# Kernel tuning notes

Measured on AMD Instinct MI355X. Metric: run time of the kernel, lower is better.

The kernel has to match this reference:

```python
"""Hybrid decoder block: parallel retention + sliding-window GQA-with-sinks mixers, then squared-ReLU MLP.

Inputs:
  x             (BATCH, SEQ, D_MODEL) float32 residual stream
  per-layer weights stacked on a leading DEPTH axis (see setup_inputs)
Output:
  (BATCH, SEQ, D_MODEL) float32

Per layer (sandwich RMSNorm around both sub-layers):
  h = RMSNorm_pre(x)
  [q_r, k_r, v_r, g_r, q_s, k_s, v_s, gate_r, gate_s] = h @ W_in   (one combined projection)
  y_r = (swish(g_r) * GroupNorm(Retention_chunkwise(q_r, k_r, v_r))) @ W_ret_out
  y_s = SWA_GQA_sinks_ALiBi(q_s, k_s, v_s) @ W_swa_out
  x  += RMSNorm_post((sigmoid(gate_r) * y_r + sigmoid(gate_s) * y_s) @ W_out)
  x  += RMSNorm_post(relu(RMSNorm_pre(x) @ W_up)^2 @ W_down)
"""
import jax, jax.numpy as jnp
from jax import lax
import numpy as np

D_MODEL = 1024
BATCH = 4
SEQ = 8192
DEPTH = 1

RET_HEADS = 4
RET_DK = 128
RET_DV = 256
RET_CHUNK = 128
SWA_HEADS = 8
SWA_KV_HEADS = 2
SWA_DH = 64
WINDOW = 128
D_FF = 4 * D_MODEL
EPS = 1e-6

RET_QK = RET_HEADS * RET_DK
RET_V = RET_HEADS * RET_DV
SWA_Q = SWA_HEADS * SWA_DH
SWA_KV = SWA_KV_HEADS * SWA_DH
IN_SPLITS = (RET_QK, RET_QK, RET_V, RET_V, SWA_Q, SWA_KV, SWA_KV, D_MODEL, D_MODEL)
D_IN = sum(IN_SPLITS)
SPLIT_IDX = tuple(int(i) for i in np.cumsum(IN_SPLITS)[:-1])


def rmsnorm(x, g):
    xf = x.astype(jnp.float32)
    y = xf * lax.rsqrt(jnp.mean(xf * xf, axis=-1, keepdims=True) + EPS)
    return (y * g.astype(jnp.float32)).astype(x.dtype)


def retention_chunkwise(q, k, v):
    """q,k: (B,T,H,dk), v: (B,T,H,dv) -> per-head group-normed retention (B,T,H,dv), float32."""
    B, T, H, dk = q.shape
    dv = v.shape[-1]
    C = RET_CHUNK
    N = T // C
    f32 = jnp.float32
    log_gamma = jnp.log(1.0 - jnp.exp2(-5.0 - jnp.arange(H, dtype=f32)))
    q = q.astype(f32).reshape(B, N, C, H, dk)
    k = k.astype(f32).reshape(B, N, C, H, dk) * (dk ** -0.5)
    v = v.astype(f32).reshape(B, N, C, H, dv)
    pos = jnp.arange(C, dtype=f32)
    diff = pos[:, None] - pos[None, :]
    causal = diff >= 0
    decay = jnp.where(causal[None], jnp.exp(log_gamma[:, None, None] * jnp.where(causal, diff, 0.0)[None]), 0.0)
    qk = jnp.einsum('bnihd,bnjhd->bnhij', q, k) * decay[None, None]
    o_inner = jnp.einsum('bnhij,bnjhe->bnihe', qk, v)
    k_dec = k * jnp.exp(log_gamma[None, :] * (C - 1.0 - pos)[:, None])[None, None, :, :, None]
    kv = jnp.einsum('bnjhd,bnjhe->nbhde', k_dec, v)
    chunk_decay = jnp.exp(log_gamma * C)[None, :, None, None]

    def step(s, kv_n):
        return chunk_decay * s + kv_n, s

    _, s_prev = lax.scan(step, jnp.zeros((B, H, dk, dv), f32), kv)
    q_dec = q * jnp.exp(log_gamma[None, :] * (pos + 1.0)[:, None])[None, None, :, :, None]
    o_cross = jnp.einsum('bnihd,nbhde->bnihe', q_dec, s_prev)
    o = (o_inner + o_cross).reshape(B, T, H, dv)
    mu = jnp.mean(o, axis=-1, keepdims=True)
    var = jnp.mean(jnp.square(o - mu), axis=-1, keepdims=True)
    return (o - mu) * lax.rsqrt(var + EPS)


def swa_gqa_sinks(q, k, v, sinks):
    """q: (B,T,Hq,dh), k,v: (B,T,G,dh), sinks: (Hq,) -> (B,T,Hq*dh) float32.
    Causal window of WINDOW keys (t-WINDOW < s <= t), ALiBi penalty, per-head sink logit in the denominator."""
    B, T, Hq, dh = q.shape
    G = k.shape[2]
    R = Hq // G
    W = WINDOW
    N = T // W
    f32 = jnp.float32
    qb = q.reshape(B, N, W, G, R, dh)
    kb = k.reshape(B, N, W, G, dh)
    vb = v.reshape(B, N, W, G, dh)
    pad = ((0, 0), (1, 0), (0, 0), (0, 0), (0, 0))
    kk = jnp.concatenate([jnp.pad(kb, pad)[:, :-1], kb], axis=2)
    vv = jnp.concatenate([jnp.pad(vb, pad)[:, :-1], vb], axis=2)
    s = jnp.einsum('bnigrd,bnjgd->bgrnij', qb, kk).astype(f32) * (dh ** -0.5)
    qpos = jnp.arange(W)[:, None] + W
    kpos = jnp.arange(2 * W)[None, :]
    dist = qpos - kpos
    valid = (dist >= 0) & (dist < W)
    blk_valid = valid[None] & ((jnp.arange(N)[:, None, None] > 0) | (kpos >= W)[None])
    slopes = jnp.exp2(-8.0 / Hq * jnp.arange(1, Hq + 1, dtype=f32)).reshape(G, R)
    s = s - slopes[None, :, :, None, None, None] * dist.astype(f32)[None, None, None, None]
    s = jnp.where(blk_valid[None, None, None], s, -jnp.inf)
    sink = sinks.astype(f32).reshape(G, R)[None, :, :, None, None, None]
    m = jnp.maximum(jnp.max(s, axis=-1, keepdims=True), sink)
    p = jnp.exp(s - m)
    p = p / (jnp.sum(p, axis=-1, keepdims=True) + jnp.exp(sink - m))
    out = jnp.einsum('bgrnij,bnjgd->bnigrd', p, vv.astype(f32))
    return out.reshape(B, T, Hq * dh)


def setup_inputs(seed: int = 0) -> dict:
    key = jax.random.key(seed)
    ks = jax.random.split(key, 13)
    f32 = jnp.float32

    def dense(k, fan_in, fan_out):
        return jax.random.normal(k, (DEPTH, fan_in, fan_out), f32) * (fan_in ** -0.5)

    def gain(k):
        return 1.0 + 0.02 * jax.random.normal(k, (DEPTH, D_MODEL), f32)

    return {
        "x": jax.random.normal(ks[0], (BATCH, SEQ, D_MODEL), f32),
        "pre_mix_norm": gain(ks[1]),
        "w_in": dense(ks[2], D_MODEL, D_IN),
        "w_ret_out": dense(ks[3], RET_V, D_MODEL),
        "w_swa_out": dense(ks[4], SWA_Q, D_MODEL),
        "w_out": dense(ks[5], D_MODEL, D_MODEL),
        "sinks": 0.5 * jax.random.normal(ks[6], (DEPTH, SWA_HEADS), f32),
        "post_mix_norm": gain(ks[7]),
        "pre_mlp_norm": gain(ks[8]),
        "w_up": dense(ks[9], D_MODEL, D_FF),
        "w_down": dense(ks[10], D_FF, D_MODEL),
        "post_mlp_norm": gain(ks[11]),
    }


def reference(x, pre_mix_norm, w_in, w_ret_out, w_swa_out, w_out, sinks, post_mix_norm, pre_mlp_norm, w_up, w_down, post_mlp_norm):
    B, T, _ = x.shape
    dt = x.dtype
    for l in range(DEPTH):
        h = rmsnorm(x, pre_mix_norm[l])
        proj = h @ w_in[l]
        q_r, k_r, v_r, g_r, q_s, k_s, v_s, gate_r, gate_s = jnp.split(proj, SPLIT_IDX, axis=-1)
        ret = retention_chunkwise(q_r.reshape(B, T, RET_HEADS, RET_DK),
                                  k_r.reshape(B, T, RET_HEADS, RET_DK),
                                  v_r.reshape(B, T, RET_HEADS, RET_DV)).reshape(B, T, RET_V)
        ret = (jax.nn.silu(g_r.astype(jnp.float32)) * ret).astype(dt)
        y_r = ret @ w_ret_out[l]
        swa = swa_gqa_sinks(q_s.reshape(B, T, SWA_HEADS, SWA_DH),
                            k_s.reshape(B, T, SWA_KV_HEADS, SWA_DH),
                            v_s.reshape(B, T, SWA_KV_HEADS, SWA_DH),
                            sinks[l]).astype(dt)
        y_s = swa @ w_swa_out[l]
        merged = jax.nn.sigmoid(gate_r) * y_r + jax.nn.sigmoid(gate_s) * y_s
        x = x + rmsnorm(merged @ w_out[l], post_mix_norm[l])
        h = rmsnorm(x, pre_mlp_norm[l])
        u = jnp.square(jax.nn.relu(h @ w_up[l]))
        x = x + rmsnorm(u @ w_down[l], post_mlp_norm[l])
    return x
```

## Files before the change

### kernel.hip

```cpp
#include <hip/hip_runtime.h>
#include <hip/hip_cooperative_groups.h>
#include <cstdio>
#include <cstdint>
namespace cg = cooperative_groups;

constexpr int M = 32768, D = 1024, DIN = 5888, FF = 4096, SEQ = 8192;
constexpr float EPS = 1e-6f;
constexpr size_t MiB = 1u << 20;
constexpr size_t OFF_WIN = 1 * MiB, OFF_WR = 13 * MiB, OFF_WS = 15 * MiB, OFF_WO = 16 * MiB, OFF_WUP = 18 * MiB, OFF_WDN = 26 * MiB;
constexpr size_t OFF_QR = 40 * MiB, OFF_KR = 72 * MiB, OFF_VR = 104 * MiB, OFF_GR = 168 * MiB, OFF_QS = 232 * MiB, OFF_KVS = 264 * MiB,
                 OFF_GTR = 280 * MiB, OFF_GTS = 344 * MiB, OFF_ST = 408 * MiB;
constexpr size_t OFF_T = 40 * MiB, OFF_MG = 104 * MiB, OFF_Z = 168 * MiB, OFF_H2 = 40 * MiB, OFF_U = 104 * MiB, OFF_DD = 360 * MiB, WS_NEED = 488 * MiB;
constexpr size_t OUT_SWA = 64 * MiB;
namespace pg8 {
#define PG8_LAS __attribute__((address_space(3)))
typedef unsigned short bf16_t;
typedef short bf16x8 __attribute__((ext_vector_type(8)));
typedef float f32x4 __attribute__((ext_vector_type(4)));
typedef unsigned u32x4 __attribute__((ext_vector_type(4)));
constexpr int BM = 256, BK = 64, HALF = 128, HTB = HALF * BK * 2  , STAGE_BYTES = 8 * HTB, NXCD = 8, WGM = 8;

__host__ __device__ __forceinline__ int lds_byte(int r, int c) { const int st = (r >> 4) * 2 + (c >> 5), rr = r & 15, cc = c & 31, ob = rr * 64 + cc * 2; return st * 1024 + (ob ^ (((ob >> 9) & 1) << 5)); }
__host__ __device__ __forceinline__ void stage_rc(int b, int& R, int& C) { const int st = b / 1024, sb = b % 1024, swz = sb ^ (((sb >> 9) & 1) << 5); R = (st >> 1) * 16 + swz / 64; C = (st & 1) * 32 + (swz % 64) / 2; }
__host__ __device__ __forceinline__ int perm32(int rho) { const int n = rho >> 4, i = rho & 15; return 8 * (i >> 2) + 4 * n + (i & 3); }
// ... 107 lines not shown
            for (int m = 0; m < 4; ++m) { const size_t ro = (size_t)(row0 + ai * HALF + m * 16) * 1024 + col0;
#pragma unroll
                for (int bj = 0; bj < 2; ++bj) { f32x4 s0, s1; ld8(GS_ + ro + bj * HALF, s0, s1); st8(O + ro + bj * HALF, acc[ai][bj][m][0] * s0, acc[ai][bj][m][1] * s1); } }
    }
};
struct OneUnit {
    StaticOrder base; int pass;
    __device__ bool next(int i, Unit& u) const { if (i != 0) return false; return base.next(pass, u); }
    __device__ __forceinline__ void a_ready(const Unit&) const {}
    __device__ __forceinline__ void done(const Unit&) const {}
};
struct RowSq {
    float* slots;
    unsigned* cnt;
    float eps;
    __device__ __forceinline__ void run(const f32x4 (&v)[2][2][4][2], const Unit& u, int wr, int wc, int fr, int fq, PG8_LAS unsigned char* lds, int wid, int lane) const {
        PG8_LAS float* P = (PG8_LAS float*)lds;
        PG8_LAS float* S = (PG8_LAS float*)(lds + 8192);
#pragma unroll
        for (int ai = 0; ai < 2; ++ai)
#pragma unroll
            for (int m = 0; m < 4; ++m) {
                float s = 0.f;
#pragma unroll
                for (int bj = 0; bj < 2; ++bj)
#pragma unroll
                    for (int n = 0; n < 2; ++n) { const f32x4 x = v[ai][bj][m][n]; s += (x[0] * x[0] + x[1] * x[1]) + (x[2] * x[2] + x[3] * x[3]); }
                s += __shfl_xor(s, 16); s += __shfl_xor(s, 32);
                if (fq == 0) P[(ai * HALF + wr * 64 + m * 16 + fr) * 4 + wc] = s;
            }
        asm volatile("s_waitcnt lgkmcnt(0)" ::: "memory"); __builtin_amdgcn_s_barrier(); asm volatile("" ::: "memory");
        const int row = wid * 32 + (lane & 31);
        if (lane < 32) {
            const float tot = (P[row * 4 + 0] + P[row * 4 + 1]) + (P[row * 4 + 2] + P[row * 4 + 3]);
            __hip_atomic_store(slots + (size_t)(u.pm * BM + row) * 4 + u.pn, tot, __ATOMIC_RELAXED, __HIP_MEMORY_SCOPE_AGENT);
        }
        asm volatile("s_waitcnt vmcnt(0)" ::: "memory");
        if (lane == 0) __hip_atomic_fetch_add(cnt + 64 * u.pm, 1u, __ATOMIC_RELAXED, __HIP_MEMORY_SCOPE_AGENT);
        if (wid == 0) {
            unsigned spins = 0;
            while ((unsigned)__builtin_amdgcn_readfirstlane(__hip_atomic_load(cnt + 64 * u.pm, __ATOMIC_RELAXED, __HIP_MEMORY_SCOPE_AGENT)) < 32u) {
                __builtin_amdgcn_s_sleep(2); if (++spins > (1u << 24)) break; }
            __builtin_amdgcn_fence(__ATOMIC_ACQUIRE, "agent");
        }
        asm volatile("s_waitcnt vmcnt(0) lgkmcnt(0)" ::: "memory"); __builtin_amdgcn_s_barrier(); asm volatile("" ::: "memory");
        if (lane < 32) {
            const float* sl = slots + (size_t)(u.pm * BM + row) * 4; float t = 0.f;
#pragma unroll
            for (int k = 0; k < 4; ++k) t += __hip_atomic_load(sl + k, __ATOMIC_RELAXED, __HIP_MEMORY_SCOPE_AGENT);
            S[row] = rsqrtf(t * (1.0f / 1024.0f) + eps);
        }
        asm volatile("s_waitcnt lgkmcnt(0)" ::: "memory"); __builtin_amdgcn_s_barrier(); asm volatile("" ::: "memory");
    }
};
struct EpiRmsResRms {
    static constexpr bool PERM = true, AFTER_DRAIN = true; static constexpr int MID_T = -1;
    const float* base; bf16_t* out; bf16_t* xn; const float* g1; const float* g2; RowSq st1, st2;
    __device__ __forceinline__ void fused(f32x4 (&acc)[2][2][4][2], const Unit& u, int wr, int wc, int fr, int fq, PG8_LAS unsigned char* lds, int wid, int lane) const {
        typedef unsigned u32x2v __attribute__((ext_vector_type(2)));
        const PG8_LAS float* S = (const PG8_LAS float*)(lds + 8192);
        const int col0 = u.pn * BM + wc * 32 + 8 * fq;
        st1.run(acc, u, wr, wc, fr, fq, lds, wid, lane);
#pragma unroll
        for (int ai = 0; ai < 2; ++ai)
#pragma unroll
            for (int m = 0; m < 4; ++m) { const int r = ai * HALF + wr * 64 + m * 16 + fr; const float sr = S[r]; const size_t off = (size_t)(u.pm * BM + r) * 1024 + col0;
#pragma unroll
                for (int bj = 0; bj < 2; ++bj)
#pragma unroll
                    for (int n = 0; n < 2; ++n) { const f32x4 bs = *(const f32x4*)(base + off + bj * HALF + n * 4); const f32x4 gv = *(const f32x4*)(g1 + col0 + bj * HALF + n * 4);
                        acc[ai][bj][m][n] = bs + acc[ai][bj][m][n] * sr * gv; }
                asm volatile("" : "+v"(acc[ai][0][m][0]), "+v"(acc[ai][0][m][1]), "+v"(acc[ai][1][m][0]), "+v"(acc[ai][1][m][1]));
                if (m & 1) asm volatile("" ::: "memory"); }
        st2.run(acc, u, wr, wc, fr, fq, lds, wid, lane);
#pragma unroll
        for (int ai = 0; ai < 2; ++ai)
#pragma unroll
            for (int m = 0; m < 4; ++m) { const int r = ai * HALF + wr * 64 + m * 16 + fr; const float sr = S[r]; const size_t off = (size_t)(u.pm * BM + r) * 1024 + col0;
#pragma unroll
                for (int bj = 0; bj < 2; ++bj) { const f32x4 xa = acc[ai][bj][m][0], xb = acc[ai][bj][m][1];
                    u32x4 w1; w1.x = cvt_pk_bf16(xa[0], xa[1]); w1.y = cvt_pk_bf16(xa[2], xa[3]); w1.z = cvt_pk_bf16(xb[0], xb[1]); w1.w = cvt_pk_bf16(xb[2], xb[3]); *(u32x4*)(out + off + bj * HALF) = w1;
                    const f32x4 ga = *(const f32x4*)(g2 + col0 + bj * HALF), gb = *(const f32x4*)(g2 + col0 + bj * HALF + 4); const f32x4 oa = xa * sr * ga, ob = xb * sr * gb;
                    u32x4 w; w.x = cvt_pk_bf16(oa[0], oa[1]); w.y = cvt_pk_bf16(oa[2], oa[3]); w.z = cvt_pk_bf16(ob[0], ob[1]); w.w = cvt_pk_bf16(ob[2], ob[3]); *(u32x4*)(xn + off + bj * HALF) = w; }
                asm volatile("" ::: "memory"); }
    }
};
struct EpiRmsRes {
    static constexpr bool PERM = true, AFTER_DRAIN = true; static constexpr int MID_T = -1;
    const bf16_t* base; float* out; const float* g1; RowSq st;
    __device__ __forceinline__ void fused(f32x4 (&acc)[2][2][4][2], const Unit& u, int wr, int wc, int fr, int fq, PG8_LAS unsigned char* lds, int wid, int lane) const {
        const PG8_LAS float* S = (const PG8_LAS float*)(lds + 8192);
        const int col0 = u.pn * BM + wc * 32 + 8 * fq;
        st.run(acc, u, wr, wc, fr, fq, lds, wid, lane);
#pragma unroll
        for (int ai = 0; ai < 2; ++ai)
#pragma unroll
            for (int m = 0; m < 4; ++m) { const int r = ai * HALF + wr * 64 + m * 16 + fr; const float sr = S[r]; const size_t off = (size_t)(u.pm * BM + r) * 1024 + col0;
#pragma unroll
                for (int bj = 0; bj < 2; ++bj) { f32x4 ba, bb; ld8(base + off + bj * HALF, ba, bb);
                    const f32x4 ga = *(const f32x4*)(g1 + col0 + bj * HALF), gb = *(const f32x4*)(g1 + col0 + bj * HALF + 4);
                    *(f32x4*)(out + off + bj * HALF) = ba + acc[ai][bj][m][0] * sr * ga; *(f32x4*)(out + off + bj * HALF + 4) = bb + acc[ai][bj][m][1] * sr * gb; }
                if (m & 1) asm volatile("" ::: "memory"); }
    }
};
template <class Epi, class Sched, bool ALIGN_EPI = false, bool SP2 = false>
__device__ __forceinline__ void gemm_phase(PG8_LAS unsigned char* lds, const Gemm g, const Sched& S, const Epi& E) {
    const int tid = threadIdx.x, wid = __builtin_amdgcn_readfirstlane(tid >> 6), lane = tid & 63, wr = wid >> 2, wc = wid & 3, fr = lane & 15, fq = lane >> 4;
    const int K = g.K, nt = K / BK;
    unsigned voffA[2], voffB[2];
#pragma unroll
    for (int i = 0; i < 2; ++i) { int R, C; stage_rc(tid * 16 + i * 8192, R, C); const int Rb = Epi::PERM ? ((R & ~31) + perm32(R & 31)) : R;
        voffA[i] = (unsigned)(R * K + C) * 2u; voffB[i] = (unsigned)(Rb * K + C) * 2u; }
    const size_t kstep = (size_t)(BK * 2);
    const size_t hstep = (size_t)HALF * K * 2;
    const size_t tstep = 2 * hstep;
    const unsigned ldsw = (unsigned)wid * 1024u;
    const int aoff = lds_byte(wr * 64 + fr, fq * 8), boff = lds_byte(wc * 32 + fr, fq * 8);
#define PG8_SA(b, h) (((b) * 2 + (h)) * HTB)
#define PG8_SB(b, h) ((4 + (b) * 2 + (h)) * HTB)
#define PG8_STAGE(bufoff, gbase, voff) do { _Pragma("unroll") for (int _i = 0; _i < 2; ++_i) \
        __builtin_amdgcn_global_load_lds((const unsigned*)((const char*)(gbase) + (voff)[_i]), (PG8_LAS unsigned*)(lds + (bufoff) + ldsw + _i * 8192), 16, 0, 0); } while (0)
#define PG8_LDA(dst, b, h) do { _Pragma("unroll") for (int m = 0; m < 4; ++m) _Pragma("unroll") for (int k = 0; k < 2; ++k) dst[m][k] = *(const PG8_LAS bf16x8*)(lds + PG8_SA(b, h) + aoff + m * 2048 + k * 1024); } while (0)
#define PG8_LDB(dst, b, h) do { _Pragma("unroll") for (int n = 0; n < 2; ++n) _Pragma("unroll") for (int k = 0; k < 2; ++k) dst[n][k] = *(const PG8_LAS bf16x8*)(lds + PG8_SB(b, h) + boff + n * 2048 + k * 1024); } while (0)
#define PG8_MMA(ai, bj, At, Bt) do { __builtin_amdgcn_s_setprio(1); _Pragma("unroll") for (int m = 0; m < 4; ++m) _Pragma("unroll") for (int n = 0; n < 2; ++n) _Pragma("unroll") for (int k = 0; k < 2; ++k) \
        acc[ai][bj][m][n] = __builtin_amdgcn_mfma_f32_16x16x32_bf16(Bt[n][k], At[m][k], acc[ai][bj][m][n], 0, 0, 0); __builtin_amdgcn_s_setprio(0); } while (0)
#define PG8_WAIT_V(n) asm volatile("s_waitcnt vmcnt(" #n ")" ::: "memory")
#define PG8_WAIT_L(n) asm volatile("s_waitcnt lgkmcnt(" #n ")" ::: "memory")
#define PG8_BAR __builtin_amdgcn_s_barrier()
#define PG8_SCHED __builtin_amdgcn_sched_barrier(0)
    Unit cur, nxt; int ui = 0;
    if (!S.next(0, cur)) return;
    f32x4 acc[2][2][4][2];
#pragma unroll
    for (int a = 0; a < 2; ++a)
#pragma unroll
        for (int b = 0; b < 2; ++b)
#pragma unroll
            for (int m = 0; m < 4; ++m)
#pragma unroll
                for (int n = 0; n < 2; ++n) acc[a][b][m][n] = (f32x4){0.f, 0.f, 0.f, 0.f};
    bf16x8 At[4][2], B0[2][2], B1[2][2];
    const char* cA = (const char*)g.A + (size_t)cur.pm * tstep; const char* cB = (const char*)g.Bt + (size_t)cur.pn * tstep;
    S.a_ready(cur);
    if constexpr (SP2) {
        PG8_STAGE(PG8_SB(0, 0), cB, voffB); PG8_STAGE(PG8_SB(0, 1), cB + hstep, voffB); PG8_STAGE(PG8_SA(0, 0), cA, voffA); PG8_STAGE(PG8_SA(0, 1), cA + hstep, voffA);
        if (wr == 1) PG8_BAR;
        PG8_WAIT_V(2); PG8_BAR;
        PG8_STAGE(PG8_SB(1, 0), cB + kstep, voffB); PG8_STAGE(PG8_SA(1, 0), cA + kstep, voffA); PG8_STAGE(PG8_SB(1, 1), cB + hstep + kstep, voffB);
        PG8_WAIT_V(6); PG8_BAR;
    } else {
        PG8_STAGE(PG8_SB(0, 0), cB, voffB); PG8_STAGE(PG8_SA(0, 0), cA, voffA); PG8_STAGE(PG8_SB(0, 1), cB + hstep, voffB); PG8_STAGE(PG8_SA(0, 1), cA + hstep, voffA);
        if (wr == 1) PG8_BAR;
        PG8_WAIT_V(4); PG8_BAR;
        PG8_STAGE(PG8_SB(1, 0), cB + kstep, voffB); PG8_STAGE(PG8_SA(1, 0), cA + kstep, voffA); PG8_STAGE(PG8_SB(1, 1), cB + hstep + kstep, voffB);
        PG8_WAIT_V(6); PG8_BAR;
// ... 110 lines not shown
struct XcdBarrier {
    unsigned* bar; unsigned x;
    volatile LAS unsigned* st;
};

__device__ __forceinline__ XcdBarrier xcd_barrier_post(unsigned* bar, volatile LAS unsigned* st) {
    XcdBarrier b; b.bar = bar; b.x = xb_xcc_id(); b.st = st;
    if (threadIdx.x == 0) (void)xb_add(&bar[XB_XCNT(b.x)], 1u);
    return b;
}
__device__ __forceinline__ void xcd_barrier_complete(unsigned* bar, unsigned x, unsigned& nloc, unsigned& nx) {
    const unsigned G = gridDim.x * gridDim.y * gridDim.z;
    unsigned sum, cnt, mine, sp = 0u;
    for (;;) {
        sum = 0u; cnt = 0u; mine = 0u;
#pragma unroll
        for (unsigned j = 0; j < 16; ++j) { const unsigned c = xb_ld(&bar[XB_XCNT(j)]); sum += c; cnt += (c > 0u) ? 1u : 0u; mine = (j == x) ? c : mine; }
        if (sum == G) break;
        __builtin_amdgcn_s_sleep(1);
        if ((++sp & 255u) == 0u) { if (xb_ld(&bar[XB_TMO])) break; if (sp > XB_SPIN_CAP) { atomicAdd(&bar[XB_TMO], 1u); break; } }
    }
    nloc = mine > 0u ? mine : 1u; nx = cnt > 0u ? cnt : 1u;
}

__device__ __forceinline__ void xcd_barrier(const XcdBarrier& b) {
    asm volatile("s_waitcnt vmcnt(0)" ::: "memory");
    __syncthreads();
    if (threadIdx.x == 0) {
        unsigned* bar = b.bar;
        __builtin_amdgcn_s_waitcnt(0);
        unsigned nloc = b.st[0], nx = b.st[1];
        if (nloc == 0u) { xcd_barrier_complete(bar, b.x, nloc, nx); b.st[0] = nloc; b.st[1] = nx; }
        const unsigned old = xb_add(&bar[XB_XSUB(b.x)], 1u);
        const unsigned gen = old / nloc;
        if (old + 1u == (gen + 1u) * nloc) {
            __builtin_amdgcn_fence(__ATOMIC_RELEASE, "agent");
            asm volatile("s_waitcnt vmcnt(0)" ::: "memory");
            const unsigned og = xb_add(&bar[XB_TOP], 1u);
            const unsigned tg = og / nx;
            if (og + 1u == (tg + 1u) * nx) xb_add(&bar[XB_TOPGEN], 1u);
            else XB_SPIN(xb_ld(&bar[XB_TOPGEN]) == tg, bar);
            __builtin_amdgcn_fence(__ATOMIC_ACQUIRE, "agent");
            xb_add(&bar[XB_XGEN(b.x)], 1u);
            asm volatile("s_waitcnt vmcnt(0)" ::: "memory");
        } else {
            XB_SPIN(xb_ld(&bar[XB_XGEN(b.x)]) == gen, bar);
            __builtin_amdgcn_fence(__ATOMIC_ACQUIRE, "agent");
            asm volatile("s_waitcnt vmcnt(0)" ::: "memory");
        }
    }
    __syncthreads();
}

__device__ __forceinline__ void p0_transpose_item(const float* W, int K, int N, bf16* WT, LAS float* scr, int item, int lane, int ldk = 0, int koff = 0) {
    if (ldk == 0) ldk = K;
    const int nblk = N / 32, kb = item / nblk, nb = item % nblk, k0 = 64 * kb, n0 = 32 * nb;
    float wv[32];
#pragma unroll
    for (int i = 0; i < 32; ++i) { const int kk = 2 * i + (lane >> 5); wv[i] = W[(size_t)(k0 + kk) * N + n0 + (lane & 31)]; }
#pragma unroll
    for (int i = 0; i < 32; ++i) { const int kk = 2 * i + (lane >> 5); scr[kk * 33 + (lane & 31)] = wv[i]; }
    LDS_WAIT(); asm volatile("" ::: "memory");
    const int c = lane & 7;
#pragma unroll
    for (int j = 0; j < 4; ++j) { const int n = (lane >> 3) + 8 * j; const LAS float* s = scr + (8 * c) * 33 + n;
        v4u o; o.x = pk2(s[0 * 33], s[1 * 33]); o.y = pk2(s[2 * 33], s[3 * 33]); o.z = pk2(s[4 * 33], s[5 * 33]); o.w = pk2(s[6 * 33], s[7 * 33]);
        *(v4u*)(WT + (size_t)(n0 + n) * ldk + koff + k0 + 8 * c) = o; }
    LDS_WAIT(); asm volatile("" ::: "memory");
}

typedef short bf16x8 __attribute__((ext_vector_type(8)));
typedef short s16x4 __attribute__((ext_vector_type(4)));
typedef short v4i16_t __attribute__((ext_vector_type(4)));
__device__ __forceinline__ s16x4 trrd(const LAS unsigned char* p) { return __builtin_bit_cast(s16x4, __builtin_amdgcn_ds_read_tr16_b64_v4i16((LAS v4i16_t*)p)); }
__device__ __forceinline__ bf16x8 cat8(s16x4 a, s16x4 b) { return __builtin_shufflevector(a, b, 0, 1, 2, 3, 4, 5, 6, 7); }
__device__ __forceinline__ bf16x8 packf8(f32x4 a, f32x4 b) {
    v4u w; w.x = pg8::cvt_pk_bf16(a[0], a[1]); w.y = pg8::cvt_pk_bf16(a[2], a[3]); w.z = pg8::cvt_pk_bf16(b[0], b[1]); w.w = pg8::cvt_pk_bf16(b[2], b[3]);
    return __builtin_bit_cast(bf16x8, w);
}
__device__ __forceinline__ float vis1() { float one = 1.0f; asm volatile("" : "+v"(one)); return one; }
__device__ __forceinline__ v2u packf4(f32x4 a) { v2u w; w.x = pg8::cvt_pk_bf16(a[0], a[1]); w.y = pg8::cvt_pk_bf16(a[2], a[3]); return w; }
__device__ __forceinline__ f32x4 unpk4(v2u w) { f32x4 r; r[0] = __uint_as_float(w.x << 16); r[1] = __uint_as_float(w.x & 0xffff0000u); r[2] = __uint_as_float(w.y << 16); r[3] = __uint_as_float(w.y & 0xffff0000u); return r; }
#define MFMA16(a, b, c) __builtin_amdgcn_mfma_f32_16x16x32_bf16((a), (b), (c), 0, 0, 0)

__device__ __forceinline__ void kv_unit(LAS unsigned char* lds, const bf16* KR, const bf16* VR, bf16* ST, int unit, int tid, int lane, int wid) {
    constexpr int PBK = 288, PBV = 544;
    LAS unsigned char* Kimg = lds; LAS unsigned char* Vimg = lds + 128 * PBK;
    const int n = unit & 63, bh = unit >> 6, b = bh >> 2, h = bh & 3;
    const float lg2 = log2f(1.f - exp2f(-5.f - (float)h));
    const size_t t0 = (size_t)b * SEQ + n * 128;
#pragma unroll
    for (int it = 0; it < 4; ++it) { const int c = tid + it * NTHR, j = c >> 4, ch = c & 15;
        const v4u w = *(const v4u*)(KR + (t0 + j) * 512 + h * 128 + ch * 8); const float dec = exp2f((float)(127 - j) * lg2);
        const f32x4 a = unpk4((v2u){w.x, w.y}) * dec, bb = unpk4((v2u){w.z, w.w}) * dec;
        *(LAS bf16x8*)(Kimg + j * PBK + ch * 16) = packf8(a, bb); }
#pragma unroll
    for (int it = 0; it < 8; ++it) { const int c = tid + it * NTHR, j = c >> 5, ch = c & 31;
        *(LAS v4u*)(Vimg + j * PBV + ch * 16) = *(const v4u*)(VR + (t0 + j) * 1024 + h * 256 + ch * 8); }
    __syncthreads();
    const int c16 = lane & 15, g = lane >> 4, q = c16 >> 2, p = c16 & 3;
    f32x4 acc[8][2];
#pragma unroll
    for (int dt = 0; dt < 8; ++dt) { acc[dt][0] = (f32x4){0.f, 0.f, 0.f, 0.f}; acc[dt][1] = (f32x4){0.f, 0.f, 0.f, 0.f}; }
#pragma unroll
    for (int ks = 0; ks < 4; ++ks) {
        const LAS unsigned char* ka = Kimg + (32 * ks + 4 * g + q) * PBK + p * 8;
        const LAS unsigned char* va = Vimg + (32 * ks + 4 * g + q) * PBV + p * 8 + wid * 64;
        bf16x8 B[2];
#pragma unroll
        for (int et = 0; et < 2; ++et) B[et] = cat8(trrd(va + et * 32), trrd(va + 16 * PBV + et * 32));
#pragma unroll
        for (int dt = 0; dt < 8; ++dt) { const bf16x8 A = cat8(trrd(ka + dt * 32), trrd(ka + 16 * PBK + dt * 32));
            acc[dt][0] = MFMA16(A, B[0], acc[dt][0]); acc[dt][1] = MFMA16(A, B[1], acc[dt][1]); }
    }
// ... 388 lines not shown
                for (int k = 0; k < 8; ++k) { const int id = tid + k * NTHR; *(v4u*)(ST + (size_t)unit * 32768 + (size_t)id * 8) = *(const LAS v4u*)(lds + (id >> 4) * PT + (id & 15) * 16); }
            }
            __syncthreads();
        } else {
            constexpr int PK = 144, PV = 160;
            LAS unsigned char* Kimg = lds; LAS unsigned char* Vimg = lds + 256 * PK;
            const int unit = it - 1024, g2 = unit & 1, n = (unit >> 1) & 63, b = unit >> 7; const size_t t0 = (size_t)b * SEQ + n * 128;
            const int jt0 = 2 * (wid >> 1), i = 16 * wid + c16;
#pragma unroll
            for (int k = 0; k < 4; ++k) { const int c = tid + k * NTHR, j = c >> 3, ch = c & 7; *(LAS v4u*)(Kimg + j * PK + ch * 16) = r[k]; *(LAS v4u*)(Vimg + j * PV + ch * 16) = r[4 + k]; }
            bf16x8 qfa[4][2];
#pragma unroll
            for (int rh = 0; rh < 4; ++rh)
#pragma unroll
                for (int ks = 0; ks < 2; ++ks) qfa[rh][ks] = *(const bf16x8*)(QS + (t0 + i) * 512 + (g2 * 4 + rh) * 64 + 32 * ks + 8 * g);
            __syncthreads();
            if (it + stride < 1536) p2_load(KR, VR, KVS, it + stride, tid, r);
#pragma unroll
            for (int rh = 0; rh < 4; ++rh) {
                const int hq = g2 * 4 + rh;
                const float slope = exp2f(-(float)(hq + 1)), sink = sinks[hq];
                bf16x8 qf[2]; qf[0] = qfa[rh][0]; qf[1] = qfa[rh][1];
                f32x4 s[10];
#pragma unroll
                for (int jt = 0; jt < 10; ++jt) { s[jt] = (f32x4){0.f, 0.f, 0.f, 0.f};
#pragma unroll
                    for (int ks = 0; ks < 2; ++ks) { const bf16x8 A = *(const LAS bf16x8*)(Kimg + (16 * (jt0 + jt) + c16) * PK + (32 * ks + 8 * g) * 2); s[jt] = MFMA16(A, qf[ks], s[jt]); } }
                float mx = sink;
#pragma unroll
                for (int jt = 0; jt < 10; ++jt)
#pragma unroll
                    for (int rr = 0; rr < 4; ++rr) { const int j = 16 * (jt0 + jt) + 4 * g + rr, dist = i + 128 - j;
                        const bool valid = dist >= 0 && dist < 128 && (n > 0 || j >= 128);
                        const float v = valid ? s[jt][rr] - slope * (float)dist : -INFINITY; s[jt][rr] = v; mx = fmaxf(mx, v); }
                mx = fmaxf(mx, __shfl_xor(mx, 16)); mx = fmaxf(mx, __shfl_xor(mx, 32));
                float l = 0.f;
#pragma unroll
                for (int jt = 0; jt < 10; ++jt)
#pragma unroll
                    for (int rr = 0; rr < 4; ++rr) { const float v = s[jt][rr]; const float pe = (v == -INFINITY) ? 0.f : __expf(v - mx); s[jt][rr] = pe; l += pe; }
                l += __shfl_xor(l, 16); l += __shfl_xor(l, 32); l += __expf(sink - mx);
                const float inv = 1.f / l;
                bf16x8 pf[5];
#pragma unroll
                for (int kp = 0; kp < 5; ++kp) pf[kp] = packf8(s[2 * kp] * inv, s[2 * kp + 1] * inv);
                f32x4 o[4];
#pragma unroll
                for (int dt = 0; dt < 4; ++dt) o[dt] = (f32x4){0.f, 0.f, 0.f, 0.f};
#pragma unroll
                for (int kp = 0; kp < 5; ++kp) { const LAS unsigned char* va = Vimg + (16 * (jt0 + 2 * kp) + 4 * g + q) * PV + p * 8;
#pragma unroll
                    for (int dt = 0; dt < 4; ++dt) o[dt] = MFMA16(cat8(trrd(va + dt * 32), trrd(va + 16 * PV + dt * 32)), pf[kp], o[dt]); }
#pragma unroll
                for (int dt = 0; dt < 4; ++dt) *(LAS v2u*)(lds + 77824 + i * 528 + (rh * 64 + 16 * dt + 4 * g) * 2) = packf4(o[dt] * vis1());
                __builtin_amdgcn_sched_barrier(0);
            }
            __syncthreads();
#pragma unroll
            for (int k = 0; k < 8; ++k) { const int id = tid + k * NTHR, row = id >> 5, ch = id & 31;
                *(v4u*)(SWA + (t0 + row) * 1536 + g2 * 256 + ch * 8) = *(const LAS v4u*)(lds + 77824 + row * 528 + ch * 16); }
            __syncthreads();
        }
    }
}
struct Args { const float* in[12]; float* out; unsigned char* ws; int ph_lo, ph_hi; };
constexpr int NPH = 9;
#ifndef PROBE_REP
#define PROBE_REP (-1)
#endif

__global__ void __launch_bounds__(NTHR, 2) mega(Args a) {
    extern __shared__ __attribute__((aligned(16))) unsigned char lds_raw[];
    LAS unsigned char* lds = (LAS unsigned char*)lds_raw;
    cg::grid_group grid = cg::this_grid();
    const int tid = threadIdx.x, lane = tid & 63, wid = __builtin_amdgcn_readfirstlane(tid >> 6);
    const int G = gridDim.x, gw = blockIdx.x * NWAVES + wid, NGW = G * NWAVES;
    unsigned char* ws = a.ws;
    const float* x = a.in[0]; const float* g_premix = a.in[1]; const float* sinks = a.in[6];
    const float* g_postmix = a.in[7]; const float* g_premlp = a.in[8]; const float* g_postmlp = a.in[11];
    bf16* Win_t = (bf16*)(ws + OFF_WIN); bf16* Wr_t = (bf16*)(ws + OFF_WR); bf16* Ws_t = (bf16*)(ws + OFF_WS); bf16* Wo_t = (bf16*)(ws + OFF_WO);
    bf16* Wup_t = (bf16*)(ws + OFF_WUP); bf16* Wdn_t = (bf16*)(ws + OFF_WDN);
    bf16* QR = (bf16*)(ws + OFF_QR); bf16* KR = (bf16*)(ws + OFF_KR); bf16* VR = (bf16*)(ws + OFF_VR); bf16* GR = (bf16*)(ws + OFF_GR);
    bf16* QS = (bf16*)(ws + OFF_QS); bf16* KVS = (bf16*)(ws + OFF_KVS); bf16* GTR = (bf16*)(ws + OFF_GTR); bf16* GTS = (bf16*)(ws + OFF_GTS);
    bf16* ST = (bf16*)(ws + OFF_ST); bf16* TB = (bf16*)(ws + OFF_T); bf16* MG = (bf16*)(ws + OFF_MG); float* Z = (float*)(ws + OFF_Z);
    bf16* H2 = (bf16*)(ws + OFF_H2); bf16* U = (bf16*)(ws + OFF_U); float* DD = (float*)(ws + OFF_DD);
    bf16* HB = (bf16*)a.out; bf16* RET = (bf16*)a.out; bf16* SWA = (bf16*)a.out + 1024;
    float* X1 = a.out; bf16* X1B = (bf16*)(ws + OFF_DD);
    unsigned* CNT = (unsigned*)ws; float* SL1 = (float*)(ws + 34 * MiB); float* SL2 = (float*)(ws + 34 * MiB + 512 * 1024); float* SL3 = (float*)(ws + 35 * MiB);
    const int lo = a.ph_lo, hi = a.ph_hi;
    volatile LAS unsigned* bst = (volatile LAS unsigned*)(lds + LDS_BYTES - 64);
    if (tid < 2) bst[tid] = 0u;
    __syncthreads();
    const XcdBarrier bar = xcd_barrier_post((unsigned*)ws + 24576, bst);
    if (a.ph_lo < 0) grid.sync();
#define IN(k) (lo <= (k) && (k) < hi)
#define SEAM(k) do { if (IN(k) && IN((k) + 1)) { xcd_barrier(bar); } } while (0)

    if (IN(0)) {
        LAS float* scr = (LAS float*)(lds + wid * 16384);
        constexpr int I0 = 16 * 184, I1 = 16 * 32, I2 = 8 * 32, I3 = 16 * 32, I4 = 16 * 128, I5 = 64 * 32, NIT = I0 + I1 + I2 + I3;
        for (int it = gw; it < NIT; it += NGW) {
            int r = it;
            if (r < I0) { p0_transpose_item(a.in[2], 1024, DIN, Win_t, scr, r, lane); continue; } r -= I0;
            if (r < I1) { p0_transpose_item(a.in[3], 1024, 1024, Wr_t, scr, r, lane, 1536, 0); continue; } r -= I1;
            if (r < I2) { p0_transpose_item(a.in[4], 512, 1024, Wr_t, scr, r, lane, 1536, 1024); continue; } r -= I2;
            p0_transpose_item(a.in[5], 1024, 1024, Wo_t, scr, r, lane);
        }
        for (int m0 = gw; m0 < M; m0 += 2 * NGW) {
            const int m1 = (m0 + NGW < M) ? m0 + NGW : m0;
            const f32x4* xr0 = (const f32x4*)(x + (size_t)m0 * D) + lane; const f32x4* xr1 = (const f32x4*)(x + (size_t)m1 * D) + lane; f32x4 v0[4], v1[4]; float s0 = 0.f, s1 = 0.f;
#pragma unroll
            for (int j = 0; j < 4; ++j) { v0[j] = xr0[64 * j]; v1[j] = xr1[64 * j]; }
#pragma unroll
            for (int j = 0; j < 4; ++j) { s0 += (v0[j].x * v0[j].x + v0[j].y * v0[j].y) + (v0[j].z * v0[j].z + v0[j].w * v0[j].w); s1 += (v1[j].x * v1[j].x + v1[j].y * v1[j].y) + (v1[j].z * v1[j].z + v1[j].w * v1[j].w); }
            const float rs0 = rsqrtf(wave_sum(s0) * (1.f / D) + EPS), rs1 = rsqrtf(wave_sum(s1) * (1.f / D) + EPS);
            unsigned long long* o80 = (unsigned long long*)(HB + (size_t)m0 * D) + lane; unsigned long long* o81 = (unsigned long long*)(HB + (size_t)m1 * D) + lane;
#pragma unroll
            for (int j = 0; j < 4; ++j) { const f32x4 g = ((const f32x4*)g_premix)[lane + 64 * j]; const f32x4 a0 = v0[j] * rs0 * g, a1 = v1[j] * rs1 * g;
                o80[64 * j] = (unsigned long long)pk2(a0.x, a0.y) | ((unsigned long long)pk2(a0.z, a0.w) << 32);
                o81[64 * j] = (unsigned long long)pk2(a1.x, a1.y) | ((unsigned long long)pk2(a1.z, a1.w) << 32); }
        }
    }
    SEAM(0);
    if (IN(1)) {
        pg8::Gemm g{HB, Win_t, M, DIN, 1024}; pg8::StaticOrder S; S.init(M, DIN, G, (int)blockIdx.x);
        pg8::EpiB<0> E{ws, nullptr, 0, nullptr, nullptr};
        pg8::gemm_phase<pg8::EpiB<0>, pg8::StaticOrder, true, true>(lds, g, S, E);
        {
            constexpr int I4 = 16 * 128, I5 = 64 * 32, NU = (M / 256) * (DIN / 256);
            const int nfull = NU / G, rem = NU - nfull * G;
            const int nidle = G - rem;
            if (rem > 0 && (int)blockIdx.x >= rem) {
                __syncthreads();
                LAS float* scr = (LAS float*)(lds + wid * 16384);
                for (int it = ((int)blockIdx.x - rem) * NWAVES + wid; it < I4 + I5; it += nidle * NWAVES) {
                    if (it < I4) p0_transpose_item(a.in[9], 1024, FF, Wup_t, scr, it, lane);
                    else p0_transpose_item(a.in[10], FF, 1024, Wdn_t, scr, it - I4, lane);
                }
            } else if (rem == 0) {
                __syncthreads();
                LAS float* scr = (LAS float*)(lds + wid * 16384);
                for (int it = gw; it < I4 + I5; it += NGW) {
                    if (it < I4) p0_transpose_item(a.in[9], 1024, FF, Wup_t, scr, it, lane);
                    else p0_transpose_item(a.in[10], FF, 1024, Wdn_t, scr, it - I4, lane);
                }
            }
        }
    }
    SEAM(1);
    if (IN(2)) {
        p2_phase(lds, KR, VR, ST, QS, KVS, sinks, SWA, (int)blockIdx.x, G, tid, lane, wid);
    }
    SEAM(2);
    if (IN(3)) {
        for (int idx = blockIdx.x * NTHR + tid; idx < 16 * 256 * 32; idx += G * NTHR) {
            const int d4 = idx & 31, e = (idx >> 5) & 255, bh = idx >> 13, h = bh & 3;
            const float cd = exp2f(128.f * log2f(1.f - exp2f(-5.f - (float)h)));
            bf16* p = ST + ((size_t)(bh * 64) * 256 + e) * 128 + d4 * 4;
            f32x4 s = (f32x4){0.f, 0.f, 0.f, 0.f};
#pragma unroll 1
            for (int n0 = 0; n0 < 64; n0 += 16) {
                v2u w[16];
#pragma unroll
                for (int u = 0; u < 16; ++u) w[u] = *(const v2u*)(p + (size_t)(n0 + u) * 32768);
#pragma unroll
                for (int u = 0; u < 16; ++u) { *(v2u*)(p + (size_t)(n0 + u) * 32768) = packf4(s); s = s * cd + unpk4(w[u]); }
            }
        }
    }
    SEAM(3);
    if (IN(4)) {
#if USE_NEW_RET
        ret_phase(lds, QR, KR, VR, GR, ST, RET, (int)blockIdx.x, G, tid, lane, wid);
#else
        for (int unit = blockIdx.x; unit < 1024; unit += G) ret_unit(lds, QR, KR, VR, GR, ST, RET, unit, tid, lane, wid);
#endif
    }
    SEAM(4);
    if (IN(5)) {
        pg8::Gemm g{RET, Wr_t, M, 1024, 1536}; pg8::StaticOrder S; S.init(M, 1024, G, (int)blockIdx.x);
        pg8::EpiMerged E{MG, GTR, GTS};
        pg8::gemm_phase<pg8::EpiMerged, pg8::StaticOrder, true, true>(lds, g, S, E);
    }
    SEAM(5);
    if (IN(6)) {
#pragma unroll 1
        for (int pass = 0; pass < (512 + G - 1) / G; ++pass) {
            pg8::Gemm g{MG, Wo_t, M, 1024, 1024}; pg8::OneUnit S; S.base.init(M, 1024, G, (int)blockIdx.x); S.pass = pass;
            pg8::RowSq st1{SL1, CNT, EPS}, st2{SL2, CNT + 8192, EPS};
            pg8::EpiRmsResRms E{x, X1B, H2, g_postmix, g_premlp, st1, st2};
            pg8::gemm_phase<pg8::EpiRmsResRms, pg8::OneUnit, false, true>(lds, g, S, E);
            __syncthreads();
        }
    }
    SEAM(6);
    if (IN(7)) {
        pg8::Gemm g{H2, Wup_t, M, FF, 1024}; pg8::StaticOrder S; S.init(M, FF, G, (int)blockIdx.x);
        pg8::EpiB<3> E{ws, U, FF, nullptr, nullptr};
        pg8::gemm_phase<pg8::EpiB<3>, pg8::StaticOrder, true, true>(lds, g, S, E);
    }
    SEAM(7);
    if (IN(8)) {
#pragma unroll 1
        for (int pass = 0; pass < (512 + G - 1) / G; ++pass) {
            pg8::Gemm g{U, Wdn_t, M, 1024, FF}; pg8::OneUnit S; S.base.init(M, 1024, G, (int)blockIdx.x); S.pass = pass;
            pg8::RowSq st{SL3, CNT + 16384, EPS};
            pg8::EpiRmsRes E{X1B, X1, g_postmlp, st};
            pg8::gemm_phase<pg8::EpiRmsRes, pg8::OneUnit, false, true>(lds, g, S, E);
            __syncthreads();
        }
    }
#undef IN
#undef SEAM
}

extern "C" void kernel_launch(void* const* d_in, const int* in_sizes, int n_in, void* d_out, int out_size, void* d_ws, size_t ws_size, hipStream_t stream) {
    static int grid = 0;
    if (grid == 0) {
        if (n_in != 12 || in_sizes[0] != M * D || out_size != M * D || ws_size < WS_NEED) { fprintf(stderr, "kernel_launch: unexpected shapes (n_in %d, ws %zu)\n", n_in, ws_size); grid = -1; return; }
        int dev = 0, cus = 0, per_cu = 0;
        hipGetDevice(&dev); hipDeviceGetAttribute(&cus, hipDeviceAttributeMultiprocessorCount, dev);
        hipFuncSetAttribute((const void*)mega, hipFuncAttributeMaxDynamicSharedMemorySize, LDS_BYTES);
        hipOccupancyMaxActiveBlocksPerMultiprocessor(&per_cu, (const void*)mega, NTHR, LDS_BYTES);
        if (per_cu < 1) { fprintf(stderr, "kernel_launch: occupancy query says %d blocks/CU\n", per_cu); per_cu = 1; }
        (void)hipGetLastError();
        grid = cus * 1;
    }
    if (grid < 0) return;
    if (hipMemsetAsync(d_ws, 0, 128 * 1024, stream) != hipSuccess) { fprintf(stderr, "kernel_launch: memset failed\n"); return; }
    Args a{};
    for (int i = 0; i < 12; ++i) a.in[i] = (const float*)d_in[i];
    a.out = (float*)d_out; a.ws = (unsigned char*)d_ws; a.ph_lo = 0; a.ph_hi = NPH;
    void* args[] = {&a};
    hipError_t e = hipLaunchCooperativeKernel((const void*)mega, dim3(grid), dim3(NTHR), args, LDS_BYTES, stream);
    if (e != hipSuccess) fprintf(stderr, "cooperative launch failed: %s (grid %d)\n", hipGetErrorString(e), grid);
}
```

Before: 1.303 ms.

## Defer pre-MLP RMSNorm into up-projection epilogue and fold gain into W_up

The pre-MLP RMSNorm gain is now multiplied into W_up during the weight transpose. The out-projection epilogue only publishes per-row partial sums of squares, replacing the second cross-block spin-wait and the separate normalized activation write (H2). The up-projection then reads the residual bf16 directly and applies the row scale after the squared-ReLU, using relu(s·h)^2 = s^2·relu(h)^2. Separately, SWA outputs are stored straight to global memory instead of being staged through LDS, and the barrier-state LDS slot is relocated. The trade-off is a few extra per-row loads in the up-GEMM epilogue and uncoalesced SWA stores.

```diff
diff --git a/kernel.hip b/kernel.hip
--- a/kernel.hip
+++ b/kernel.hip
@@ -183,10 +183,28 @@
         }
         asm volatile("s_waitcnt lgkmcnt(0)" ::: "memory"); __builtin_amdgcn_s_barrier(); asm volatile("" ::: "memory");
     }
+    __device__ __forceinline__ void publish(const f32x4 (&v)[2][2][4][2], const Unit& u, int wr, int wc, int fr, int fq, PG8_LAS unsigned char* lds, int wid, int lane) const {
+        PG8_LAS float* P = (PG8_LAS float*)lds;
+#pragma unroll
+        for (int ai = 0; ai < 2; ++ai)
+#pragma unroll
+            for (int m = 0; m < 4; ++m) {
+                float s = 0.f;
+#pragma unroll
+                for (int bj = 0; bj < 2; ++bj)
+#pragma unroll
+                    for (int n = 0; n < 2; ++n) { const f32x4 x = v[ai][bj][m][n]; s += (x[0] * x[0] + x[1] * x[1]) + (x[2] * x[2] + x[3] * x[3]); }
+                s += __shfl_xor(s, 16); s += __shfl_xor(s, 32);
+                if (fq == 0) P[(ai * HALF + wr * 64 + m * 16 + fr) * 4 + wc] = s;
+            }
+        asm volatile("s_waitcnt lgkmcnt(0)" ::: "memory"); __builtin_amdgcn_s_barrier(); asm volatile("" ::: "memory");
+        const int row = wid * 32 + (lane & 31);
+        if (lane < 32) slots[(size_t)(u.pm * BM + row) * 4 + u.pn] = (P[row * 4 + 0] + P[row * 4 + 1]) + (P[row * 4 + 2] + P[row * 4 + 3]);
+    }
 };
 struct EpiRmsResRms {
     static constexpr bool PERM = true, AFTER_DRAIN = true; static constexpr int MID_T = -1;
-    const float* base; bf16_t* out; bf16_t* xn; const float* g1; const float* g2; RowSq st1, st2;
+    const float* base; bf16_t* out; const float* g1; RowSq st1, st2;
     __device__ __forceinline__ void fused(f32x4 (&acc)[2][2][4][2], const Unit& u, int wr, int wc, int fr, int fq, PG8_LAS unsigned char* lds, int wid, int lane) const {
         typedef unsigned u32x2v __attribute__((ext_vector_type(2)));
         const PG8_LAS float* S = (const PG8_LAS float*)(lds + 8192);
@@ -203,16 +221,14 @@
                         acc[ai][bj][m][n] = bs + acc[ai][bj][m][n] * sr * gv; }
                 asm volatile("" : "+v"(acc[ai][0][m][0]), "+v"(acc[ai][0][m][1]), "+v"(acc[ai][1][m][0]), "+v"(acc[ai][1][m][1]));
                 if (m & 1) asm volatile("" ::: "memory"); }
-        st2.run(acc, u, wr, wc, fr, fq, lds, wid, lane);
+        st2.publish(acc, u, wr, wc, fr, fq, lds, wid, lane);
 #pragma unroll
         for (int ai = 0; ai < 2; ++ai)
 #pragma unroll
-            for (int m = 0; m < 4; ++m) { const int r = ai * HALF + wr * 64 + m * 16 + fr; const float sr = S[r]; const size_t off = (size_t)(u.pm * BM + r) * 1024 + col0;
+            for (int m = 0; m < 4; ++m) { const int r = ai * HALF + wr * 64 + m * 16 + fr; const size_t off = (size_t)(u.pm * BM + r) * 1024 + col0;
 #pragma unroll
                 for (int bj = 0; bj < 2; ++bj) { const f32x4 xa = acc[ai][bj][m][0], xb = acc[ai][bj][m][1];
-                    u32x4 w1; w1.x = cvt_pk_bf16(xa[0], xa[1]); w1.y = cvt_pk_bf16(xa[2], xa[3]); w1.z = cvt_pk_bf16(xb[0], xb[1]); w1.w = cvt_pk_bf16(xb[2], xb[3]); *(u32x4*)(out + off + bj * HALF) = w1;
-                    const f32x4 ga = *(const f32x4*)(g2 + col0 + bj * HALF), gb = *(const f32x4*)(g2 + col0 + bj * HALF + 4); const f32x4 oa = xa * sr * ga, ob = xb * sr * gb;
-                    u32x4 w; w.x = cvt_pk_bf16(oa[0], oa[1]); w.y = cvt_pk_bf16(oa[2], oa[3]); w.z = cvt_pk_bf16(ob[0], ob[1]); w.w = cvt_pk_bf16(ob[2], ob[3]); *(u32x4*)(xn + off + bj * HALF) = w; }
+                    u32x4 w1; w1.x = cvt_pk_bf16(xa[0], xa[1]); w1.y = cvt_pk_bf16(xa[2], xa[3]); w1.z = cvt_pk_bf16(xb[0], xb[1]); w1.w = cvt_pk_bf16(xb[2], xb[3]); *(u32x4*)(out + off + bj * HALF) = w1; }
                 asm volatile("" ::: "memory"); }
     }
 };
@@ -232,6 +248,24 @@
                     const f32x4 ga = *(const f32x4*)(g1 + col0 + bj * HALF), gb = *(const f32x4*)(g1 + col0 + bj * HALF + 4);
                     *(f32x4*)(out + off + bj * HALF) = ba + acc[ai][bj][m][0] * sr * ga; *(f32x4*)(out + off + bj * HALF + 4) = bb + acc[ai][bj][m][1] * sr * gb; }
                 if (m & 1) asm volatile("" ::: "memory"); }
+    }
+};
+
+struct EpiUp {
+    static constexpr bool PERM = true, AFTER_DRAIN = false; static constexpr int MID_T = -1;
+    bf16_t* O; const float* part;
+    __device__ __forceinline__ void operator()(const f32x4 (&acc)[2][2][4][2], const Unit& u, int wr, int wc, int fr, int fq) const {
+        const int row0 = u.pm * BM + wr * 64 + fr, col0 = u.pn * BM + wc * 32 + 8 * fq;
+#pragma unroll
+        for (int ai = 0; ai < 2; ++ai)
+#pragma unroll
+            for (int m = 0; m < 4; ++m) { const int row = row0 + ai * HALF + m * 16; const f32x4 pp = *(const f32x4*)(part + (size_t)row * 4);
+                const float sc = __builtin_amdgcn_rcpf(((pp[0] + pp[1]) + (pp[2] + pp[3])) * (1.0f / 1024.0f) + 1e-6f); const size_t ro = (size_t)row * FF + col0;
+#pragma unroll
+                for (int bj = 0; bj < 2; ++bj) { f32x4 v0 = acc[ai][bj][m][0], v1 = acc[ai][bj][m][1];
+#pragma unroll
+                    for (int q = 0; q < 4; ++q) { const float a = fmaxf(v0[q], 0.f), b = fmaxf(v1[q], 0.f); v0[q] = a * a * sc; v1[q] = b * b * sc; }
+                    st8(O + ro + bj * HALF, v0, v1); } }
     }
 };
 template <class Epi, class Sched, bool ALIGN_EPI = false, bool SP2 = false>
@@ -448,14 +482,14 @@
     __syncthreads();
 }
 
-__device__ __forceinline__ void p0_transpose_item(const float* W, int K, int N, bf16* WT, LAS float* scr, int item, int lane, int ldk = 0, int koff = 0) {
+__device__ __forceinline__ void p0_transpose_item(const float* W, int K, int N, bf16* WT, LAS float* scr, int item, int lane, int ldk = 0, int koff = 0, const float* gk = nullptr) {
     if (ldk == 0) ldk = K;
     const int nblk = N / 32, kb = item / nblk, nb = item % nblk, k0 = 64 * kb, n0 = 32 * nb;
     float wv[32];
 #pragma unroll
     for (int i = 0; i < 32; ++i) { const int kk = 2 * i + (lane >> 5); wv[i] = W[(size_t)(k0 + kk) * N + n0 + (lane & 31)]; }
 #pragma unroll
-    for (int i = 0; i < 32; ++i) { const int kk = 2 * i + (lane >> 5); scr[kk * 33 + (lane & 31)] = wv[i]; }
+    for (int i = 0; i < 32; ++i) { const int kk = 2 * i + (lane >> 5); scr[kk * 33 + (lane & 31)] = gk ? wv[i] * gk[k0 + kk] : wv[i]; }
     LDS_WAIT(); asm volatile("" ::: "memory");
     const int c = lane & 7;
 #pragma unroll
@@ -950,13 +984,9 @@
 #pragma unroll
                     for (int dt = 0; dt < 4; ++dt) o[dt] = MFMA16(cat8(trrd(va + dt * 32), trrd(va + 16 * PV + dt * 32)), pf[kp], o[dt]); }
 #pragma unroll
-                for (int dt = 0; dt < 4; ++dt) *(LAS v2u*)(lds + 77824 + i * 528 + (rh * 64 + 16 * dt + 4 * g) * 2) = packf4(o[dt] * vis1());
+                for (int dt = 0; dt < 4; ++dt) *(v2u*)(SWA + (t0 + i) * 1536 + hq * 64 + 16 * dt + 4 * g) = packf4(o[dt] * vis1());
                 __builtin_amdgcn_sched_barrier(0);
             }
-            __syncthreads();
-#pragma unroll
-            for (int k = 0; k < 8; ++k) { const int id = tid + k * NTHR, row = id >> 5, ch = id & 31;
-                *(v4u*)(SWA + (t0 + row) * 1536 + g2 * 256 + ch * 8) = *(const LAS v4u*)(lds + 77824 + row * 528 + ch * 16); }
             __syncthreads();
         }
     }
@@ -986,7 +1016,7 @@
     float* X1 = a.out; bf16* X1B = (bf16*)(ws + OFF_DD);
     unsigned* CNT = (unsigned*)ws; float* SL1 = (float*)(ws + 34 * MiB); float* SL2 = (float*)(ws + 34 * MiB + 512 * 1024); float* SL3 = (float*)(ws + 35 * MiB);
     const int lo = a.ph_lo, hi = a.ph_hi;
-    volatile LAS unsigned* bst = (volatile LAS unsigned*)(lds + LDS_BYTES - 64);
+    volatile LAS unsigned* bst = (volatile LAS unsigned*)(lds + 131072 + 64);
     if (tid < 2) bst[tid] = 0u;
     __syncthreads();
     const XcdBarrier bar = xcd_barrier_post((unsigned*)ws + 24576, bst);
@@ -1032,14 +1062,14 @@
                 __syncthreads();
                 LAS float* scr = (LAS float*)(lds + wid * 16384);
                 for (int it = ((int)blockIdx.x - rem) * NWAVES + wid; it < I4 + I5; it += nidle * NWAVES) {
-                    if (it < I4) p0_transpose_item(a.in[9], 1024, FF, Wup_t, scr, it, lane);
+                    if (it < I4) p0_transpose_item(a.in[9], 1024, FF, Wup_t, scr, it, lane, 0, 0, g_premlp);
                     else p0_transpose_item(a.in[10], FF, 1024, Wdn_t, scr, it - I4, lane);
                 }
             } else if (rem == 0) {
                 __syncthreads();
                 LAS float* scr = (LAS float*)(lds + wid * 16384);
                 for (int it = gw; it < I4 + I5; it += NGW) {
-                    if (it < I4) p0_transpose_item(a.in[9], 1024, FF, Wup_t, scr, it, lane);
+                    if (it < I4) p0_transpose_item(a.in[9], 1024, FF, Wup_t, scr, it, lane, 0, 0, g_premlp);
                     else p0_transpose_item(a.in[10], FF, 1024, Wdn_t, scr, it - I4, lane);
                 }
             }
@@ -1086,16 +1116,16 @@
         for (int pass = 0; pass < (512 + G - 1) / G; ++pass) {
             pg8::Gemm g{MG, Wo_t, M, 1024, 1024}; pg8::OneUnit S; S.base.init(M, 1024, G, (int)blockIdx.x); S.pass = pass;
             pg8::RowSq st1{SL1, CNT, EPS}, st2{SL2, CNT + 8192, EPS};
-            pg8::EpiRmsResRms E{x, X1B, H2, g_postmix, g_premlp, st1, st2};
+            pg8::EpiRmsResRms E{x, X1B, g_postmix, st1, st2};
             pg8::gemm_phase<pg8::EpiRmsResRms, pg8::OneUnit, false, true>(lds, g, S, E);
             __syncthreads();
         }
     }
     SEAM(6);
     if (IN(7)) {
-        pg8::Gemm g{H2, Wup_t, M, FF, 1024}; pg8::StaticOrder S; S.init(M, FF, G, (int)blockIdx.x);
-        pg8::EpiB<3> E{ws, U, FF, nullptr, nullptr};
-        pg8::gemm_phase<pg8::EpiB<3>, pg8::StaticOrder, true, true>(lds, g, S, E);
+        pg8::Gemm g{X1B, Wup_t, M, FF, 1024}; pg8::StaticOrder S; S.init(M, FF, G, (int)blockIdx.x);
+        pg8::EpiUp E{U, SL2};
+        pg8::gemm_phase<pg8::EpiUp, pg8::StaticOrder, true, true>(lds, g, S, E);
     }
     SEAM(7);
     if (IN(8)) {
```

Result: no change. 1.281 ms (-1.7%).
